# Performance work log

Hardware: AMD Instinct MI355X
Metric: run time of the kernel (lower is better)

The kernel has to match this reference:

```python
"""Two layers of a chunk-causal hybrid encoder trunk with parallel head groups.

Each layer applies a pre-RMSNorm and then ONE combined input projection whose columns are
partitioned among three token-mixer head groups:
  A: differential attention (4 heads, ALiBi, chunk-causal mask, per-head subln)
  B: forgetting attention (6 heads, cumulative log-forget-gate bias, per-frame causal)
  C: chunked attention over own + previous 8 chunks with a clipped relative-position bias (6 heads)
All attention heads use per-head QK RMS-norm. The head-group outputs are concatenated and sent
through ONE output projection into the residual. Then a pre-RMSNorm gated MLP with a causal
depthwise width-3 convolution between the up-projection and the activation, followed by a gated
per-layer input embedding (Gemma-3n style).

Inputs:  x (BATCH, SEQ, D_MODEL), p (DEPTH, BATCH, SEQ, PLE_DIM), plus per-layer weights.
Output:  (BATCH, SEQ, D_MODEL)
"""
import math
import jax, jax.numpy as jnp
from jax import lax
import numpy as np

D_MODEL = 1024
BATCH = 8
SEQ = 4096
DEPTH = 2

CHUNK = 64
Q_BLOCK = 128
HEAD_DIM = 64
H_DIFF = 4
H_FOX = 6
H_CHUNK = 6
N_PREV_CHUNKS = 8
REL_CLIP = 128
D_FF = 2816
CONV_WIDTH = 3
PLE_DIM = 256
EPS = 1e-6
NEG_INF = -1e30

W_DIFF = H_DIFF * HEAD_DIM
W_FOX = H_FOX * HEAD_DIM
W_CHUNK = H_CHUNK * HEAD_DIM
MIX_WIDTH = W_DIFF + W_FOX + W_CHUNK
IN_SIZES = (W_DIFF,) * 5 + (W_FOX,) * 3 + (H_FOX,) + (W_CHUNK,) * 3
IN_COLS = sum(IN_SIZES)
IN_SPLITS = tuple(int(c) for c in np.cumsum(IN_SIZES)[:-1])
ALIBI_SLOPES = tuple(2.0 ** (-8.0 * (h + 1) / H_DIFF) for h in range(H_DIFF))


def rms_norm(x, g):
    xf = x.astype(jnp.float32)
    y = xf * lax.rsqrt(jnp.mean(xf * xf, axis=-1, keepdims=True) + EPS)
    return (y * g.astype(jnp.float32)).astype(x.dtype)


def split_heads(t, n_heads):
    return t.reshape(t.shape[0], t.shape[1], n_heads, HEAD_DIM)


def query_blocks(q):
    b, s = q.shape[0], q.shape[1]
    q = q.reshape((b, s // Q_BLOCK, Q_BLOCK) + q.shape[2:])
    return jnp.swapaxes(q, 0, 1)


def merge_blocks(o):
    nb, b, qb, h, d = o.shape
    return jnp.swapaxes(o, 0, 1).reshape(b, nb * qb, h * d)


def diff_attention(q1, q2, k1, k2, v, lam, subln_g, lam_init):
    S = k1.shape[1]
    slopes = jnp.asarray(ALIBI_SLOPES, jnp.float32)
    kpos = jnp.arange(S)
    scale = HEAD_DIM ** -0.5

    def block(args):
        q1b, q2b, blk = args
        qpos = blk * Q_BLOCK + jnp.arange(Q_BLOCK)
        dist = jnp.abs(qpos[:, None] - kpos[None, :]).astype(jnp.float32)
        bias = -slopes[:, None, None] * dist
        allowed = (kpos[None, :] // CHUNK) <= (qpos[:, None] // CHUNK)

        def probs(qb, k):
            s = jnp.einsum('bqhd,bkhd->bhqk', qb, k).astype(jnp.float32) * scale + bias
            s = jnp.where(allowed, s, NEG_INF)
            return jax.nn.softmax(s, axis=-1)

        a = probs(q1b, k1) - lam * probs(q2b, k2)
        return jnp.einsum('bhqk,bkhd->bqhd', a.astype(v.dtype), v)

    nb = S // Q_BLOCK
    o = lax.map(block, (query_blocks(q1), query_blocks(q2), jnp.arange(nb)))
    o = rms_norm(o, subln_g) * (1.0 - lam_init)
    return merge_blocks(o)


def forgetting_attention(q, k, v, log_f):
    B, S, H, _ = q.shape
    F = jnp.cumsum(log_f, axis=1)
    F_k = jnp.transpose(F, (0, 2, 1))
    F_q = jnp.transpose(query_blocks(F), (0, 1, 3, 2))
    kpos = jnp.arange(S)
    scale = HEAD_DIM ** -0.5

    def block(args):
        qb, fq, blk = args
        qpos = blk * Q_BLOCK + jnp.arange(Q_BLOCK)
        s = jnp.einsum('bqhd,bkhd->bhqk', qb, k).astype(jnp.float32) * scale
        s = s + fq[..., None] - F_k[:, :, None, :]
        allowed = kpos[None, :] <= qpos[:, None]
        s = jnp.where(allowed, s, NEG_INF)
        pr = jax.nn.softmax(s, axis=-1)
        return jnp.einsum('bhqk,bkhd->bqhd', pr.astype(v.dtype), v)

    nb = S // Q_BLOCK
    o = lax.map(block, (query_blocks(q), F_q, jnp.arange(nb)))
    return merge_blocks(o)


def chunk_band(t):
    b, s, h, d = t.shape
    nc = s // CHUNK
    tc = t.reshape(b, nc, CHUNK, h, d)
    tp = jnp.pad(tc, ((0, 0), (N_PREV_CHUNKS, 0), (0, 0), (0, 0), (0, 0)))
    return jnp.concatenate([tp[:, j:j + nc] for j in range(N_PREV_CHUNKS + 1)], axis=2)


def chunk_attention(q, k, v, rel_table):
    B, S, H, d = q.shape
    nc = S // CHUNK
    band_len = (N_PREV_CHUNKS + 1) * CHUNK
    qc = q.reshape(B, nc, CHUNK, H, d)
    kb = chunk_band(k)
    vb = chunk_band(v)
    qq = np.arange(CHUNK)[:, None]
    kk = np.arange(band_len)[None, :]
    rel = N_PREV_CHUNKS * CHUNK + qq - kk
    idx = np.clip(rel, -REL_CLIP, REL_CLIP) + REL_CLIP
    bias = rel_table[:, idx].astype(jnp.float32)
    key_chunk = (jnp.arange(nc)[:, None] - N_PREV_CHUNKS
                 + (jnp.arange(band_len) // CHUNK)[None, :])
    valid = (key_chunk >= 0)[:, None, None, :]
    s = jnp.einsum('bcqhd,bckhd->bchqk', qc, kb).astype(jnp.float32) * (HEAD_DIM ** -0.5) + bias
    s = jnp.where(valid, s, NEG_INF)
    pr = jax.nn.softmax(s, axis=-1)
    o = jnp.einsum('bchqk,bckhd->bcqhd', pr.astype(v.dtype), vb)
    return o.reshape(B, S, H * d)


def conv_gated_mlp(h, w_up, conv_w, conv_b, w_down):
    u = h @ w_up
    S = u.shape[1]
    up = jnp.pad(u, ((0, 0), (CONV_WIDTH - 1, 0), (0, 0)))
    c = conv_b
    for j in range(CONV_WIDTH):
        c = c + conv_w[j] * up[:, j:j + S]
    gate, val = jnp.split(c, 2, axis=-1)
    return (jax.nn.silu(gate) * val) @ w_down


def setup_inputs(seed: int = 0) -> dict:
    key = jax.random.key(seed)
    ks = jax.random.split(key, 20)
    f32 = jnp.float32
    nrm = lambda k, shape, s: jax.random.normal(k, shape, f32) * s
    gain = lambda k, shape: 1.0 + 0.05 * jax.random.normal(k, shape, f32)
    return {
        "x": jax.random.normal(ks[0], (BATCH, SEQ, D_MODEL), f32),
        "p": jax.random.normal(ks[1], (DEPTH, BATCH, SEQ, PLE_DIM), f32),
        "ln_mix": gain(ks[2], (DEPTH, D_MODEL)),
        "w_in": nrm(ks[3], (DEPTH, D_MODEL, IN_COLS), D_MODEL ** -0.5),
        "qk_gain": gain(ks[4], (DEPTH, 6, HEAD_DIM)),
        "lam_params": nrm(ks[5], (DEPTH, 4, HEAD_DIM), 0.1),
        "subln_gain": gain(ks[6], (DEPTH, HEAD_DIM)),
        "fgate_bias": jax.random.uniform(ks[7], (DEPTH, H_FOX), f32, 1.0, 4.0),
        "rel_bias": nrm(ks[8], (DEPTH, H_CHUNK, 2 * REL_CLIP + 1), 0.1),
        "w_out": nrm(ks[9], (DEPTH, MIX_WIDTH, D_MODEL), MIX_WIDTH ** -0.5),
        "ln_ffn": gain(ks[10], (DEPTH, D_MODEL)),
        "w_up": nrm(ks[11], (DEPTH, D_MODEL, 2 * D_FF), D_MODEL ** -0.5),
        "conv_w": nrm(ks[12], (DEPTH, CONV_WIDTH, 2 * D_FF), CONV_WIDTH ** -0.5),
        "conv_b": nrm(ks[13], (DEPTH, 2 * D_FF), 0.02),
        "w_down": nrm(ks[14], (DEPTH, D_FF, D_MODEL), D_FF ** -0.5),
        "ln_ple": gain(ks[15], (DEPTH, D_MODEL)),
        "w_ple_gate": nrm(ks[16], (DEPTH, D_MODEL, D_MODEL), D_MODEL ** -0.5),
        "w_ple_proj": nrm(ks[17], (DEPTH, PLE_DIM, D_MODEL), PLE_DIM ** -0.5),
    }


def reference(x, p, ln_mix, w_in, qk_gain, lam_params, subln_gain, fgate_bias, rel_bias,
              w_out, ln_ffn, w_up, conv_w, conv_b, w_down, ln_ple, w_ple_gate, w_ple_proj):
    h = x
    for i in range(DEPTH):
        hn = rms_norm(h, ln_mix[i])
        z = hn @ w_in[i]
        (q1, q2, k1, k2, va, qf, kf, vf, fg, qc, kc, vc) = jnp.split(z, IN_SPLITS, axis=-1)
        g = qk_gain[i]
        q1 = rms_norm(split_heads(q1, H_DIFF), g[0])
        q2 = rms_norm(split_heads(q2, H_DIFF), g[0])
        k1 = rms_norm(split_heads(k1, H_DIFF), g[1])
        k2 = rms_norm(split_heads(k2, H_DIFF), g[1])
        va = split_heads(va, H_DIFF)
        lp = lam_params[i].astype(jnp.float32)
        lam_init = 0.8 - 0.6 * math.exp(-0.3 * i)
        lam = jnp.exp(jnp.sum(lp[0] * lp[1])) - jnp.exp(jnp.sum(lp[2] * lp[3])) + lam_init
        o_a = diff_attention(q1, q2, k1, k2, va, lam, subln_gain[i], lam_init)
        qf = rms_norm(split_heads(qf, H_FOX), g[2])
        kf = rms_norm(split_heads(kf, H_FOX), g[3])
        vf = split_heads(vf, H_FOX)
        log_f = jax.nn.log_sigmoid(fg.astype(jnp.float32) + fgate_bias[i].astype(jnp.float32))
        o_b = forgetting_attention(qf, kf, vf, log_f)
        qc = rms_norm(split_heads(qc, H_CHUNK), g[4])
        kc = rms_norm(split_heads(kc, H_CHUNK), g[5])
        vc = split_heads(vc, H_CHUNK)
        o_c = chunk_attention(qc, kc, vc, rel_bias[i])
        h = h + jnp.concatenate([o_a, o_b, o_c], axis=-1) @ w_out[i]
        h = h + conv_gated_mlp(rms_norm(h, ln_ffn[i]), w_up[i], conv_w[i], conv_b[i], w_down[i])
        gate = jax.nn.sigmoid(rms_norm(h, ln_ple[i]) @ w_ple_gate[i])
        h = h + (p[i] @ w_ple_proj[i]) * gate
    return h
```

## Files before the change

kernel.hip:

```cpp
#include <hip/hip_runtime.h>
#include <hip/hip_cooperative_groups.h>
#include <cstdio>
#include <cstdint>
namespace cg = cooperative_groups;

#define LAS __attribute__((address_space(3)))
typedef unsigned short bf16_t;
typedef short bf16x8 __attribute__((ext_vector_type(8)));
typedef short s16x4 __attribute__((ext_vector_type(4)));
typedef float f32x4 __attribute__((ext_vector_type(4)));
typedef float f32x16 __attribute__((ext_vector_type(16)));
typedef unsigned u32x4 __attribute__((ext_vector_type(4)));
typedef unsigned u32x2 __attribute__((ext_vector_type(2)));
typedef float f32x2_t __attribute__((ext_vector_type(2)));
typedef __bf16 bf16x2_t __attribute__((ext_vector_type(2)));

constexpr int NB = 8, SEQ = 4096, T = NB * SEQ, DM = 1024, ZP = 3584, DFF = 2816, UPN = 5632, PLED = 256, INC = 3590;
constexpr float EPS = 1e-6f, LOG2E = 1.4426950408889634f, C2 = 0.125f * 1.4426950408889634f;

constexpr size_t WS_CTL = 0;
constexpr size_t SZ_WIN = (size_t)ZP * DM * 2, SZ_WOUT = (size_t)DM * DM * 2, SZ_WUP = (size_t)UPN * DM * 2, SZ_WDN = (size_t)DM * DFF * 2, SZ_WGT = (size_t)DM * DM * 2, SZ_WPJ = (size_t)DM * PLED * 2;
constexpr size_t SZ_PB = (size_t)T * PLED * 2, SZ_HN = (size_t)T * DM * 2, SZ_Z = (size_t)T * ZP * 2, SZ_LOGF = (size_t)T * 6 * 4, SZ_EDGE = (size_t)128 * 22 * 1024 * 4;
constexpr size_t WS_WIN = 16384;
constexpr int CTL_Q = 3584;
// ... 50 lines not shown
    unsigned* bar; unsigned x;
    volatile LAS unsigned* st;
};

__device__ __forceinline__ XcdBarrier xcd_barrier_post(unsigned* bar, volatile LAS unsigned* st) {
    XcdBarrier b; b.bar = bar; b.x = xb_xcc_id(); b.st = st;
    if (threadIdx.x == 0) (void)xb_add(&bar[XB_XCNT(b.x)], 1u);
    return b;
}
__device__ __forceinline__ void xcd_barrier_complete(unsigned* bar, unsigned x, unsigned& nloc, unsigned& nx) {
    const unsigned G = gridDim.x * gridDim.y * gridDim.z;
    unsigned sum, cnt, mine, sp = 0u;
    for (;;) {
        sum = 0u; cnt = 0u; mine = 0u;
#pragma unroll
        for (unsigned j = 0; j < 16; ++j) { const unsigned c = xb_ld(&bar[XB_XCNT(j)]); sum += c; cnt += (c > 0u) ? 1u : 0u; mine = (j == x) ? c : mine; }
        if (sum == G) break;
        __builtin_amdgcn_s_sleep(1);
        if ((++sp & 255u) == 0u) { if (xb_ld(&bar[XB_TMO])) break; if (sp > XB_SPIN_CAP) { atomicAdd(&bar[XB_TMO], 1u); break; } }
    }
    nloc = mine > 0u ? mine : 1u; nx = cnt > 0u ? cnt : 1u;
}

__device__ __forceinline__ void xcd_barrier(const XcdBarrier& b, const bool xb_is_leader) {
    asm volatile("s_waitcnt vmcnt(0)" ::: "memory");
    __syncthreads();
    if (xb_is_leader) {
        unsigned* bar = b.bar;
        __builtin_amdgcn_s_waitcnt(0);
        unsigned nloc = b.st[0], nx = b.st[1];
        if (nloc == 0u) { xcd_barrier_complete(bar, b.x, nloc, nx); b.st[0] = nloc; b.st[1] = nx; }
        const unsigned old = xb_add(&bar[XB_XSUB(b.x)], 1u);
        const unsigned gen = old / nloc;
        if (old + 1u == (gen + 1u) * nloc) {
            __builtin_amdgcn_fence(__ATOMIC_RELEASE, "agent");
            asm volatile("s_waitcnt vmcnt(0)" ::: "memory");
            const unsigned og = xb_add(&bar[XB_TOP], 1u);
            const unsigned tg = og / nx;
            if (og + 1u == (tg + 1u) * nx) xb_add(&bar[XB_TOPGEN], 1u);
            else XB_SPIN(xb_ld(&bar[XB_TOPGEN]) == tg, bar);
            __builtin_amdgcn_fence(__ATOMIC_ACQUIRE, "agent");
            xb_add(&bar[XB_XGEN(b.x)], 1u);
            asm volatile("s_waitcnt vmcnt(0)" ::: "memory");
        } else {
            XB_SPIN(xb_ld(&bar[XB_XGEN(b.x)]) == gen, bar);
            __builtin_amdgcn_fence(__ATOMIC_ACQUIRE, "agent");
            asm volatile("s_waitcnt vmcnt(0)" ::: "memory");
        }
    }
    __syncthreads();
}
namespace pg8 {
#define PG8_LAS __attribute__((address_space(3)))
typedef unsigned short bf16_t;
typedef short bf16x8 __attribute__((ext_vector_type(8)));
typedef float f32x4 __attribute__((ext_vector_type(4)));
typedef unsigned u32x4 __attribute__((ext_vector_type(4)));
constexpr int BM = 256, BK = 64, HALF = 128, HTB = HALF * BK * 2  , STAGE_BYTES = 8 * HTB, NXCD = 8, WGM = 8;

__host__ __device__ __forceinline__ int lds_byte(int r, int c) { const int st = (r >> 4) * 2 + (c >> 5), rr = r & 15, cc = c & 31, ob = rr * 64 + cc * 2; return st * 1024 + (ob ^ (((ob >> 9) & 1) << 5)); }
__host__ __device__ __forceinline__ void stage_rc(int b, int& R, int& C) { const int st = b / 1024, sb = b % 1024, swz = sb ^ (((sb >> 9) & 1) << 5); R = (st >> 1) * 16 + swz / 64; C = (st & 1) * 32 + (swz % 64) / 2; }
__host__ __device__ __forceinline__ int perm32(int rho) { const int n = rho >> 4, i = rho & 15; return 8 * (i >> 2) + 4 * n + (i & 3); }

struct Unit { int pm, pn; };
struct Gemm { const bf16_t* A; const bf16_t* Bt; int M, N, K; };

struct StaticOrder {
    int nM, nN, nwg, G, c;
    __host__ __device__ void init(int M, int N, int G_, int c_) { nM = M / BM; nN = N / BM; nwg = nM * nN; G = G_; c = c_; }
    __host__ __device__ bool next(int i, Unit& u) const {
        const long L = (long)i * G + c; if (L >= nwg) return false;
        int wgid = (int)L; { const int q = nwg / NXCD, r = nwg % NXCD, xcd = wgid % NXCD, off = wgid / NXCD; wgid = (xcd < r ? xcd * (q + 1) : r * (q + 1) + (xcd - r) * q) + off; }
        const int nig = WGM * nN, gid = wgid / nig, fm = gid * WGM, gsz = (nM - fm) < WGM ? (nM - fm) : WGM;
        u.pm = fm + ((wgid % nig) % gsz); u.pn = (wgid % nig) / gsz; return true;
    }
    __device__ __forceinline__ void a_ready(const Unit&) const {}
    __device__ __forceinline__ void done(const Unit&) const {}
};

#define BPERM(v, srclane) __builtin_bit_cast(float, __builtin_amdgcn_ds_bpermute((srclane) << 2, __builtin_bit_cast(int, (float)(v))))
#define PG8_EPI_BAR() do { asm volatile("s_waitcnt lgkmcnt(0)" ::: "memory"); __builtin_amdgcn_s_barrier(); asm volatile("" ::: "memory"); } while (0)

struct EpiQKV {
    static constexpr bool PERM = true, AFTER_DRAIN = false, WANTS_NEXT = false;
    bf16_t* Z; const float* gain;
    __device__ __forceinline__ void operator()(const f32x4 (&acc)[2][2][4][2], const Unit& u, int wr, int wc, int fr_in, int fq_in) const {
        int fr = fr_in, fq = fq_in; asm volatile("" : "+v"(fr), "+v"(fq));
        const int G = 4 * u.pn + wc;
        int gi; float sc = 1.f;
        if (G < 8) { gi = 0; sc = C2; } else if (G < 16) gi = 1; else if (G < 20) gi = -1; else if (G < 26) { gi = 2; sc = C2; } else if (G < 32) gi = 3;
        else if (G < 38) gi = -1; else if (G < 44) { gi = 4; sc = C2; } else if (G < 50) gi = 5; else gi = -1;
        f32x4 g[2][2];
#pragma unroll
        for (int bj = 0; bj < 2; ++bj) { g[bj][0] = (f32x4){1.f, 1.f, 1.f, 1.f}; g[bj][1] = g[bj][0]; }
        if (gi >= 0) {
#pragma unroll
            for (int bj = 0; bj < 2; ++bj) { const float* gp = gain + gi * 64 + 32 * bj + 8 * fq; g[bj][0] = *(const f32x4*)gp * sc; g[bj][1] = *(const f32x4*)(gp + 4) * sc; }
        }
        bf16_t* zb = Z + (size_t)(u.pm * BM + wr * 64 + fr) * ZP + u.pn * BM + wc * 64 + 8 * fq;
#pragma unroll
        for (int ai = 0; ai < 2; ++ai)
#pragma unroll
            for (int m = 0; m < 4; ++m) {
                float rstd = 1.f;
                if (gi >= 0) {
                    float s = 0.f;
#pragma unroll
                    for (int bj = 0; bj < 2; ++bj) { const f32x4 x0 = acc[ai][bj][m][0], x1 = acc[ai][bj][m][1];
                        s += (x0[0] * x0[0] + x0[1] * x0[1]) + (x0[2] * x0[2] + x0[3] * x0[3]) + (x1[0] * x1[0] + x1[1] * x1[1]) + (x1[2] * x1[2] + x1[3] * x1[3]); }
                    s = xor32_sum(xor16_sum(s));
                    rstd = fast_rsq(s * (1.0f / 64.0f) + EPS);
                }
#pragma unroll
                for (int bj = 0; bj < 2; ++bj) {
                    const f32x4 v0 = acc[ai][bj][m][0] * g[bj][0] * rstd, v1 = acc[ai][bj][m][1] * g[bj][1] * rstd;
                    u32x4 w; w.x = pk2(v0[0], v0[1]); w.y = pk2(v0[2], v0[3]); w.z = pk2(v1[0], v1[1]); w.w = pk2(v1[2], v1[3]);
                    *(u32x4*)(zb + (size_t)(ai * 128 + m * 16) * ZP + 32 * bj) = w;
                }
            }
    }
};

struct EpiPlain {
    static constexpr bool PERM = true, AFTER_DRAIN = false, WANTS_NEXT = false;
    bf16_t* Z;
    __device__ __forceinline__ void operator()(const f32x4 (&acc)[2][2][4][2], const Unit& u, int wr, int wc, int fr_in, int fq_in) const {
        int fr = fr_in, fq = fq_in; asm volatile("" : "+v"(fr), "+v"(fq));
#pragma unroll
        for (int ai = 0; ai < 2; ++ai)
#pragma unroll
            for (int m = 0; m < 4; ++m)
#pragma unroll
                for (int bj = 0; bj < 2; ++bj) {
                    const f32x4 v0 = acc[ai][bj][m][0], v1 = acc[ai][bj][m][1];
                    u32x4 w; w.x = pk2(v0[0], v0[1]); w.y = pk2(v0[2], v0[3]); w.z = pk2(v1[0], v1[1]); w.w = pk2(v1[2], v1[3]);
                    *(u32x4*)(Z + (size_t)(u.pm * BM + ai * 128 + wr * 64 + m * 16 + fr) * ZP + u.pn * BM + bj * HALF + wc * 32 + 8 * fq) = w;
                }
    }
};

#define BF16_LO(w) __uint_as_float((w) << 16)
#define BF16_HI(w) __uint_as_float((w) & 0xffff0000u)
struct EpiResid {
    static constexpr bool PERM = true, AFTER_DRAIN = false, WANTS_NEXT = false;
    const float* xbase; bf16_t* hb; u64_t* rsq;
    __device__ __forceinline__ void operator()(const f32x4 (&acc)[2][2][4][2], const Unit& u, int wr, int wc, int fr_in, int fq_in) const {
        int fr = fr_in, fq = fq_in; asm volatile("" : "+v"(fr), "+v"(fq));
#pragma unroll
        for (int ai = 0; ai < 2; ++ai)
#pragma unroll
            for (int m = 0; m < 4; ++m) {
                const int row = u.pm * BM + ai * 128 + wr * 64 + m * 16 + fr;
                float s = 0.f;
#pragma unroll
                for (int bj = 0; bj < 2; ++bj) {
                    const size_t off = (size_t)row * DM + u.pn * BM + bj * HALF + wc * 32 + 8 * fq;
                    f32x4 b0, b1;
                    if (xbase) { b0 = *(const f32x4*)(xbase + off); b1 = *(const f32x4*)(xbase + off + 4); }
                    else { const u32x4 q = *(const u32x4*)(hb + off);
                        b0 = (f32x4){BF16_LO(q.x), BF16_HI(q.x), BF16_LO(q.y), BF16_HI(q.y)}; b1 = (f32x4){BF16_LO(q.z), BF16_HI(q.z), BF16_LO(q.w), BF16_HI(q.w)}; }
                    const f32x4 h0 = b0 + acc[ai][bj][m][0], h1 = b1 + acc[ai][bj][m][1];
                    u32x4 w; w.x = pk2(h0[0], h0[1]); w.y = pk2(h0[2], h0[3]); w.z = pk2(h1[0], h1[1]); w.w = pk2(h1[2], h1[3]);
                    *(u32x4*)(hb + off) = w;
                    s += (h0[0] * h0[0] + h0[1] * h0[1]) + (h0[2] * h0[2] + h0[3] * h0[3]) + (h1[0] * h1[0] + h1[1] * h1[1]) + (h1[2] * h1[2] + h1[3] * h1[3]);
                }
                s = xor32_sum(xor16_sum(s));
                if (fq == 0) atomicAdd(rsq + row, (u64_t)(s * 16777216.0f));
                if (m == 3) asm volatile("" ::: "memory");
            }
    }
};

struct EpiSig {
    static constexpr bool PERM = true, AFTER_DRAIN = false, WANTS_NEXT = false;
    bf16_t* SG; const u64_t* rsq;
    __device__ __forceinline__ void operator()(const f32x4 (&acc)[2][2][4][2], const Unit& u, int wr, int wc, int fr_in, int fq_in) const {
        int fr = fr_in, fq = fq_in; asm volatile("" : "+v"(fr), "+v"(fq));
#pragma unroll
        for (int ai = 0; ai < 2; ++ai)
#pragma unroll
            for (int m = 0; m < 4; ++m) {
                const int row = u.pm * BM + ai * 128 + wr * 64 + m * 16 + fr;
                const float rs = row_rstd(rsq, row);
#pragma unroll
                for (int bj = 0; bj < 2; ++bj) {
                    const size_t off = (size_t)row * DM + u.pn * BM + bj * HALF + wc * 32 + 8 * fq;
                    const f32x4 a = acc[ai][bj][m][0] * rs, b = acc[ai][bj][m][1] * rs;
                    u32x4 w; w.x = pk2(sigmoidf_(a[0]), sigmoidf_(a[1])); w.y = pk2(sigmoidf_(a[2]), sigmoidf_(a[3]));
                    w.z = pk2(sigmoidf_(b[0]), sigmoidf_(b[1])); w.w = pk2(sigmoidf_(b[2]), sigmoidf_(b[3]));
                    *(u32x4*)(SG + off) = w;
                }
                asm volatile("" ::: "memory");
            }
    }
};

struct EpiMulAdd {
    static constexpr bool PERM = true, AFTER_DRAIN = false, WANTS_NEXT = false;
    const bf16_t* SG; bf16_t* hb; float* outf;
    __device__ __forceinline__ void operator()(const f32x4 (&acc)[2][2][4][2], const Unit& u, int wr, int wc, int fr_in, int fq_in) const {
        int fr = fr_in, fq = fq_in; asm volatile("" : "+v"(fr), "+v"(fq));
#pragma unroll
        for (int ai = 0; ai < 2; ++ai)
#pragma unroll
            for (int m = 0; m < 4; ++m)
#pragma unroll
                for (int bj = 0; bj < 2; ++bj) {
                    const size_t off = (size_t)(u.pm * BM + ai * 128 + wr * 64 + m * 16 + fr) * DM + u.pn * BM + bj * HALF + wc * 32 + 8 * fq;
                    const u32x4 s = *(const u32x4*)(SG + off), q = *(const u32x4*)(hb + off);
                    const f32x4 s0 = {BF16_LO(s.x), BF16_HI(s.x), BF16_LO(s.y), BF16_HI(s.y)}, s1 = {BF16_LO(s.z), BF16_HI(s.z), BF16_LO(s.w), BF16_HI(s.w)};
                    const f32x4 b0 = {BF16_LO(q.x), BF16_HI(q.x), BF16_LO(q.y), BF16_HI(q.y)}, b1 = {BF16_LO(q.z), BF16_HI(q.z), BF16_LO(q.w), BF16_HI(q.w)};
                    const f32x4 h0 = b0 + acc[ai][bj][m][0] * s0, h1 = b1 + acc[ai][bj][m][1] * s1;
                    if (outf) { *(f32x4*)(outf + off) = h0; *(f32x4*)(outf + off + 4) = h1; }
                    else { u32x4 w; w.x = pk2(h0[0], h0[1]); w.y = pk2(h0[2], h0[3]); w.z = pk2(h1[0], h1[1]); w.w = pk2(h1[2], h1[3]); *(u32x4*)(hb + off) = w; }
                    if (bj == 1 && (m & 1)) asm volatile("" ::: "memory");
                }
    }
};

struct EpiUp {
    static constexpr bool PERM = false, AFTER_DRAIN = false, WANTS_NEXT = true;
    bf16_t* A; const float* cw; const float* cb; float* edge; PG8_LAS float* xr; const u64_t* rsq; PG8_LAS float* prm; PG8_LAS float* rsd;
    __device__ __forceinline__ float ldp(int j, int pn) const { const int gv = j >> 9, tap = (j >> 7) & 3, col = gv * DFF + 128 * pn + (j & 127); return tap < 3 ? cw[tap * UPN + col] : cb[col]; }
    __device__ __forceinline__ void run(const f32x4 (&acc)[2][2][4][2], const Unit& u, const Unit& nxt, bool has_next, int ui, int wr, int wc, int fr_in, int fq_in) const {
        int fr = fr_in, fq = fq_in; asm volatile("" : "+v"(fr), "+v"(fq));
        const int tid = (wr * 4 + wc) * 64 + fq * 16 + fr;
        const int slot = ui & 1;
        if (ui == 0) {
            prm[slot * 1024 + tid] = ldp(tid, u.pn); prm[slot * 1024 + tid + 512] = ldp(tid + 512, u.pn);
            if (tid < 256) rsd[slot * 256 + tid] = row_rstd(rsq, u.pm * BM + tid);
            PG8_EPI_BAR();
        }
        float nx0 = 0.f, nx1 = 0.f, nrs = 1.f;
        if (has_next) { nx0 = ldp(tid, nxt.pn); nx1 = ldp(tid + 512, nxt.pn); if (tid < 256) nrs = rsq_sum(rsq, nxt.pm * BM + tid); }
        float* eg = edge + (size_t)(u.pm * 22 + u.pn) * 1024;
        float rs[2][4];
#pragma unroll
        for (int ai = 0; ai < 2; ++ai)
#pragma unroll
            for (int m = 0; m < 4; ++m) rs[ai][m] = rsd[slot * 256 + ai * 128 + wr * 64 + m * 16 + fr];
#pragma unroll
        for (int bj = 0; bj < 2; ++bj)
#pragma unroll
            for (int n = 0; n < 2; ++n) {
                const int colt = bj * 128 + wc * 32 + n * 16 + 4 * fq;
                if (fr >= 14) {
                    *(PG8_LAS f32x4*)(xr + ((0 + wr) * 2 + (fr - 14)) * 256 + colt) = acc[0][bj][3][n] * rs[0][3];
                    *(PG8_LAS f32x4*)(xr + ((2 + wr) * 2 + (fr - 14)) * 256 + colt) = acc[1][bj][3][n] * rs[1][3];
                    if (wr == 1) *(f32x4*)(eg + (2 + fr - 14) * 256 + colt) = acc[1][bj][3][n] * rs[1][3];
                }
                if (wr == 0 && fr < 2) *(f32x4*)(eg + fr * 256 + colt) = acc[0][bj][0][n] * rs[0][0];
            }
        PG8_EPI_BAR();
#pragma unroll
        for (int n = 0; n < 2; ++n) {
            const int cl = wc * 32 + n * 16 + 4 * fq, ch = u.pn * 128 + cl;
            const PG8_LAS float* pp = prm + slot * 1024 + cl;
            const f32x4 wg0 = *(const PG8_LAS f32x4*)(pp), wg1 = *(const PG8_LAS f32x4*)(pp + 128), wg2 = *(const PG8_LAS f32x4*)(pp + 256), bg = *(const PG8_LAS f32x4*)(pp + 384);
            const f32x4 wv0 = *(const PG8_LAS f32x4*)(pp + 512), wv1 = *(const PG8_LAS f32x4*)(pp + 640), wv2 = *(const PG8_LAS f32x4*)(pp + 768), bv = *(const PG8_LAS f32x4*)(pp + 896);
#pragma unroll
            for (int ai = 0; ai < 2; ++ai) {
                const int grp = 2 * ai + wr;
                f32x4 pg = {0.f, 0.f, 0.f, 0.f}, pv = {0.f, 0.f, 0.f, 0.f};
                if (grp > 0 && fr >= 14) { pg = *(const PG8_LAS f32x4*)(xr + ((grp - 1) * 2 + (fr - 14)) * 256 + cl); pv = *(const PG8_LAS f32x4*)(xr + ((grp - 1) * 2 + (fr - 14)) * 256 + 128 + cl); }
#pragma unroll
                for (int m = 0; m < 4; ++m) {
                    const f32x4 vg = acc[ai][0][m][n] * rs[ai][m], vv = acc[ai][1][m][n] * rs[ai][m];
                    f32x4 p1g, p2g, p1v, p2v;
#pragma unroll
                    for (int i = 0; i < 4; ++i) {
                        p1g[i] = DPPF(fr == 15 ? pg[i] : vg[i], 0x121); p2g[i] = DPPF(fr >= 14 ? pg[i] : vg[i], 0x122);
                        p1v[i] = DPPF(fr == 15 ? pv[i] : vv[i], 0x121); p2v[i] = DPPF(fr >= 14 ? pv[i] : vv[i], 0x122);
                    }
                    const f32x4 cgt = bg + wg0 * p2g + wg1 * p1g + wg2 * vg, cvl = bv + wv0 * p2v + wv1 * p1v + wv2 * vv;
                    float a[4];
#pragma unroll
                    for (int i = 0; i < 4; ++i) a[i] = cgt[i] * sigmoidf_(cgt[i]) * cvl[i];
                    u32x2 w; w.x = pk2(a[0], a[1]); w.y = pk2(a[2], a[3]);
                    *(u32x2*)(A + (size_t)(u.pm * BM + ai * 128 + wr * 64 + m * 16 + fr) * DFF + ch) = w;
                    pg = vg; pv = vv;
                }
            }
        }
        if (has_next) {
            prm[(slot ^ 1) * 1024 + tid] = nx0; prm[(slot ^ 1) * 1024 + tid + 512] = nx1;
            if (tid < 256) rsd[(slot ^ 1) * 256 + tid] = fast_rsq(nrs * (1.0f / DM) + EPS);
        }
    }
};
template <class Epi, class Sched, bool ALIGN_EPI = false, bool SP2 = false>
__device__ __forceinline__ void gemm_phase(PG8_LAS unsigned char* lds, const Gemm g, const Sched& S, const Epi& E, const int tid_arg) {
    int tid_l = tid_arg; asm volatile("" : "+v"(tid_l));
    const int tid = tid_l, wid = __builtin_amdgcn_readfirstlane(tid >> 6), lane = tid & 63, wr = wid >> 2, wc = wid & 3, fr = lane & 15, fq = lane >> 4;
    const int K = g.K, nt = K / BK;
    unsigned voffA[2], voffB[2];
#pragma unroll
    for (int i = 0; i < 2; ++i) { int R, C; stage_rc(tid * 16 + i * 8192, R, C); const int Rb = Epi::PERM ? ((R & ~31) + perm32(R & 31)) : R;
        voffA[i] = (unsigned)(R * K + C) * 2u; voffB[i] = (unsigned)(Rb * K + C) * 2u; }
    const size_t kstep = (size_t)(BK * 2);
    const size_t hstep = (size_t)HALF * K * 2;
    const size_t tstep = 2 * hstep;
    const unsigned ldsw = (unsigned)wid * 1024u;
    const int aoff = lds_byte(wr * 64 + fr, fq * 8), boff = lds_byte(wc * 32 + fr, fq * 8);
#define PG8_SA(b, h) (((b) * 2 + (h)) * HTB)
#define PG8_SB(b, h) ((4 + (b) * 2 + (h)) * HTB)
#define PG8_STAGE(bufoff, gbase, voff) do { _Pragma("unroll") for (int _i = 0; _i < 2; ++_i) \
        __builtin_amdgcn_global_load_lds((const unsigned*)((const char*)(gbase) + (voff)[_i]), (PG8_LAS unsigned*)(lds + (bufoff) + ldsw + _i * 8192), 16, 0, 0); } while (0)
#define PG8_LDA(dst, b, h) do { _Pragma("unroll") for (int m = 0; m < 4; ++m) _Pragma("unroll") for (int k = 0; k < 2; ++k) dst[m][k] = *(const PG8_LAS bf16x8*)(lds + PG8_SA(b, h) + aoff + m * 2048 + k * 1024); } while (0)
#define PG8_LDB(dst, b, h) do { _Pragma("unroll") for (int n = 0; n < 2; ++n) _Pragma("unroll") for (int k = 0; k < 2; ++k) dst[n][k] = *(const PG8_LAS bf16x8*)(lds + PG8_SB(b, h) + boff + n * 2048 + k * 1024); } while (0)
#define PG8_MMA(ai, bj, At, Bt) do { __builtin_amdgcn_s_setprio(1); _Pragma("unroll") for (int m = 0; m < 4; ++m) _Pragma("unroll") for (int n = 0; n < 2; ++n) _Pragma("unroll") for (int k = 0; k < 2; ++k) \
        acc[ai][bj][m][n] = __builtin_amdgcn_mfma_f32_16x16x32_bf16(Bt[n][k], At[m][k], acc[ai][bj][m][n], 0, 0, 0); __builtin_amdgcn_s_setprio(0); } while (0)
#define PG8_WAIT_V(n) asm volatile("s_waitcnt vmcnt(" #n ")" ::: "memory")
#define PG8_WAIT_L(n) asm volatile("s_waitcnt lgkmcnt(" #n ")" ::: "memory")
#define PG8_BAR __builtin_amdgcn_s_barrier()
#define PG8_SCHED __builtin_amdgcn_sched_barrier(0)
    Unit cur, nxt; int ui = 0;
    if (!S.next(0, cur)) return;
    f32x4 acc[2][2][4][2];
#pragma unroll
    for (int a = 0; a < 2; ++a)
#pragma unroll
        for (int b = 0; b < 2; ++b)
#pragma unroll
            for (int m = 0; m < 4; ++m)
#pragma unroll
                for (int n = 0; n < 2; ++n) acc[a][b][m][n] = (f32x4){0.f, 0.f, 0.f, 0.f};
    bf16x8 At[4][2], B0[2][2], B1[2][2];
    const char* cA = (const char*)g.A + (size_t)cur.pm * tstep; const char* cB = (const char*)g.Bt + (size_t)cur.pn * tstep;
    S.a_ready(cur);
    if constexpr (SP2) {
        PG8_STAGE(PG8_SB(0, 0), cB, voffB); PG8_STAGE(PG8_SB(0, 1), cB + hstep, voffB); PG8_STAGE(PG8_SA(0, 0), cA, voffA); PG8_STAGE(PG8_SA(0, 1), cA + hstep, voffA);
        if (wr == 1) PG8_BAR;
        PG8_WAIT_V(2); PG8_BAR;
        PG8_STAGE(PG8_SB(1, 0), cB + kstep, voffB); PG8_STAGE(PG8_SA(1, 0), cA + kstep, voffA); PG8_STAGE(PG8_SB(1, 1), cB + hstep + kstep, voffB);
        PG8_WAIT_V(6); PG8_BAR;
    } else {
        PG8_STAGE(PG8_SB(0, 0), cB, voffB); PG8_STAGE(PG8_SA(0, 0), cA, voffA); PG8_STAGE(PG8_SB(0, 1), cB + hstep, voffB); PG8_STAGE(PG8_SA(0, 1), cA + hstep, voffA);
        if (wr == 1) PG8_BAR;
        PG8_WAIT_V(4); PG8_BAR;
        PG8_STAGE(PG8_SB(1, 0), cB + kstep, voffB); PG8_STAGE(PG8_SA(1, 0), cA + kstep, voffA); PG8_STAGE(PG8_SB(1, 1), cB + hstep + kstep, voffB);
        PG8_WAIT_V(6); PG8_BAR;
    }
    for (;;) {
        const bool has_next = S.next(ui + 1, nxt);
        const char* nA = has_next ? (const char*)g.A + (size_t)nxt.pm * tstep : cA; const char* nB = has_next ? (const char*)g.Bt + (size_t)nxt.pn * tstep : cB;
        for (int t = 0; t < nt; t += 2) {
            const bool last = (t == nt - 2);
            const char* a1 = cA + (size_t)(t + 1) * kstep;
            const char* a2 = last ? nA : cA + (size_t)(t + 2) * kstep; const char* b2 = last ? nB : cB + (size_t)(t + 2) * kstep;
            const char* a3 = a2 + kstep; const char* b3 = b2 + kstep;
            if (last && has_next) S.a_ready(nxt);
            if constexpr (SP2) {
            PG8_LDB(B0, 0, 0); PG8_LDB(B1, 0, 1); PG8_SCHED; PG8_LDA(At, 0, 0); PG8_STAGE(PG8_SA(1, 1), a1 + hstep, voffA);
            PG8_WAIT_V(8); PG8_WAIT_L(0); PG8_BAR; PG8_MMA(0, 0, At, B0); PG8_MMA(0, 1, At, B1); PG8_BAR; PG8_SCHED;
            PG8_LDA(At, 0, 1); PG8_STAGE(PG8_SB(0, 0), b2, voffB); PG8_STAGE(PG8_SB(0, 1), b2 + hstep, voffB); PG8_STAGE(PG8_SA(0, 0), a2, voffA);
            PG8_WAIT_V(8); PG8_WAIT_L(0); PG8_BAR; PG8_MMA(1, 0, At, B0); PG8_MMA(1, 1, At, B1); PG8_BAR; PG8_SCHED;
            PG8_LDB(B0, 1, 0); PG8_LDB(B1, 1, 1); PG8_SCHED; PG8_LDA(At, 1, 0); PG8_STAGE(PG8_SA(0, 1), a2 + hstep, voffA);
            PG8_WAIT_V(8); PG8_WAIT_L(0); PG8_BAR; PG8_MMA(0, 0, At, B0); PG8_MMA(0, 1, At, B1); PG8_BAR; PG8_SCHED;
            PG8_LDA(At, 1, 1); PG8_STAGE(PG8_SB(1, 0), b3, voffB); PG8_STAGE(PG8_SB(1, 1), b3 + hstep, voffB); PG8_STAGE(PG8_SA(1, 0), a3, voffA);
            PG8_WAIT_V(8); PG8_WAIT_L(0); PG8_BAR; PG8_MMA(1, 0, At, B0); PG8_MMA(1, 1, At, B1); PG8_BAR; PG8_SCHED;
            } else {
            PG8_LDB(B0, 0, 0); PG8_SCHED; PG8_LDA(At, 0, 0); PG8_STAGE(PG8_SA(1, 1), a1 + hstep, voffA);
            PG8_WAIT_L(8); PG8_BAR; PG8_WAIT_L(0); PG8_MMA(0, 0, At, B0); PG8_BAR; PG8_SCHED;
            PG8_LDB(B1, 0, 1); PG8_STAGE(PG8_SB(0, 0), b2, voffB);
            PG8_BAR; PG8_WAIT_L(0); PG8_MMA(0, 1, At, B1); PG8_BAR;
            PG8_LDA(At, 0, 1); PG8_STAGE(PG8_SA(0, 0), a2, voffA);
            PG8_BAR; PG8_WAIT_L(0); PG8_MMA(1, 0, At, B0); PG8_BAR; PG8_SCHED;
            PG8_STAGE(PG8_SB(0, 1), b2 + hstep, voffB);
            PG8_WAIT_V(6); PG8_BAR; PG8_MMA(1, 1, At, B1); PG8_BAR;
            PG8_LDB(B0, 1, 0); PG8_SCHED; PG8_LDA(At, 1, 0); PG8_STAGE(PG8_SA(0, 1), a2 + hstep, voffA);
            PG8_WAIT_L(8); PG8_BAR; PG8_WAIT_L(0); PG8_MMA(0, 0, At, B0); PG8_BAR; PG8_SCHED;
            PG8_LDB(B1, 1, 1); PG8_STAGE(PG8_SB(1, 0), b3, voffB);
            PG8_BAR; PG8_WAIT_L(0); PG8_MMA(0, 1, At, B1); PG8_BAR;
            PG8_LDA(At, 1, 1); PG8_STAGE(PG8_SA(1, 0), a3, voffA);
            PG8_BAR; PG8_WAIT_L(0); PG8_MMA(1, 0, At, B0); PG8_BAR; PG8_SCHED;
            PG8_STAGE(PG8_SB(1, 1), b3 + hstep, voffB);
            PG8_WAIT_V(6); PG8_BAR; PG8_MMA(1, 1, At, B1); PG8_BAR;
            }
        }
        if constexpr (ALIGN_EPI) { if (wr == 0) PG8_BAR; }
        if constexpr (!Epi::AFTER_DRAIN) { if constexpr (Epi::WANTS_NEXT) E.run(acc, cur, nxt, has_next, ui, wr, wc, fr, fq); else E(acc, cur, wr, wc, fr, fq); S.done(cur); }
// ... 26 lines not shown
}
}
template <int MODE> __device__ __forceinline__ int srccol(int n) {
    if (MODE == 1) {
        const int ct = n & 255, lg = (n & ~255) + ((ct >> 5) & 3) * 64 + (ct >> 7) * 32 + (ct & 31);
        return lg < 2432 ? lg : lg + 6; }
    if (MODE == 2) { const int pn = n >> 8, j = n & 255; return j < 128 ? 128 * pn + j : DFF + 128 * pn + (j - 128); }
    return n;
}
template <int MODE> __device__ __forceinline__ void transpose_item(const float* W, int K, int Nsrc, int Ndst, bf16_t* WT, LAS float* scr, int item, int lane, const float* kgain = nullptr) {
    const int nblk = Ndst / 32, kb = item / nblk, nb = item % nblk, k0 = 64 * kb, n0 = 32 * nb;
    const int sc = srccol<MODE>(n0 + (lane & 31));
#pragma unroll
    for (int i = 0; i < 32; ++i) { const int kk = 2 * i + (lane >> 5); scr[kk * 33 + (lane & 31)] = W[(size_t)(k0 + kk) * Nsrc + sc] * (kgain ? kgain[k0 + kk] : 1.0f); }
    asm volatile("s_waitcnt lgkmcnt(0)" ::: "memory");
    const int c = lane & 7;
#pragma unroll
    for (int j = 0; j < 4; ++j) { const int n = (lane >> 3) + 8 * j; const LAS float* s = scr + (8 * c) * 33 + n;
        u32x4 o; o.x = pk2(s[0 * 33], s[1 * 33]); o.y = pk2(s[2 * 33], s[3 * 33]); o.z = pk2(s[4 * 33], s[5 * 33]); o.w = pk2(s[6 * 33], s[7 * 33]);
        *(u32x4*)(WT + (size_t)(n0 + n) * K + k0 + 8 * c) = o; }
    asm volatile("s_waitcnt lgkmcnt(0)" ::: "memory");
}

template <bool FG, bool BIN = false> __device__ __forceinline__ void norm_phase(const float* hin, const float* gain, bf16_t* out, const float* win, const float* fbias, float* logf, int gw, int NGW, int lane) {
    float g[16];
#pragma unroll
    for (int i = 0; i < 2; ++i) { const int c0 = 8 * (lane + 64 * i); const f32x4 a = *(const f32x4*)(gain + c0), b = *(const f32x4*)(gain + c0 + 4);
        g[8 * i + 0] = a[0]; g[8 * i + 1] = a[1]; g[8 * i + 2] = a[2]; g[8 * i + 3] = a[3]; g[8 * i + 4] = b[0]; g[8 * i + 5] = b[1]; g[8 * i + 6] = b[2]; g[8 * i + 7] = b[3]; }
    float wf[6][16]; float fb[6];
    if (FG) {
#pragma unroll
        for (int i = 0; i < 2; ++i)
#pragma unroll
            for (int e = 0; e < 8; ++e) { const float* wp = win + (size_t)(8 * (lane + 64 * i) + e) * INC + 2432;
#pragma unroll
                for (int j = 0; j < 6; ++j) wf[j][8 * i + e] = wp[j] * g[8 * i + e]; }
#pragma unroll
        for (int j = 0; j < 6; ++j) fb[j] = fbias[j];
    }
    f32x4 nx[4];
    const bf16_t* hbin = (const bf16_t*)hin;
#define NORM_LD(rowi) do { _Pragma("unroll") for (int i = 0; i < 2; ++i) { const int c0 = 8 * (lane + 64 * i); \
        if (BIN) { const u32x4 q_ = *(const u32x4*)(hbin + (size_t)(rowi) * DM + c0); \
            nx[2 * i] = (f32x4){__uint_as_float(q_.x << 16), __uint_as_float(q_.x & 0xffff0000u), __uint_as_float(q_.y << 16), __uint_as_float(q_.y & 0xffff0000u)}; \
            nx[2 * i + 1] = (f32x4){__uint_as_float(q_.z << 16), __uint_as_float(q_.z & 0xffff0000u), __uint_as_float(q_.w << 16), __uint_as_float(q_.w & 0xffff0000u)}; } \
        else { nx[2 * i] = *(const f32x4*)(hin + (size_t)(rowi) * DM + c0); nx[2 * i + 1] = *(const f32x4*)(hin + (size_t)(rowi) * DM + c0 + 4); } } } while (0)
    if (gw < T) NORM_LD(gw);
    for (int row = gw; row < T; row += NGW) {
        float x[16];
#pragma unroll
        for (int i = 0; i < 4; ++i) { x[4 * i + 0] = nx[i][0]; x[4 * i + 1] = nx[i][1]; x[4 * i + 2] = nx[i][2]; x[4 * i + 3] = nx[i][3]; }
        if (row + NGW < T) NORM_LD(row + NGW);
        float ss = 0.f;
#pragma unroll
        for (int e = 0; e < 16; ++e) ss += x[e] * x[e];
        ss = wave_sum(ss);
        const float rstd = fast_rsq(ss * (1.0f / DM) + EPS);
#pragma unroll
        for (int i = 0; i < 2; ++i) { u32x4 w;
            w.x = pk2(x[8 * i + 0] * rstd * g[8 * i + 0], x[8 * i + 1] * rstd * g[8 * i + 1]); w.y = pk2(x[8 * i + 2] * rstd * g[8 * i + 2], x[8 * i + 3] * rstd * g[8 * i + 3]);
            w.z = pk2(x[8 * i + 4] * rstd * g[8 * i + 4], x[8 * i + 5] * rstd * g[8 * i + 5]); w.w = pk2(x[8 * i + 6] * rstd * g[8 * i + 6], x[8 * i + 7] * rstd * g[8 * i + 7]);
            *(u32x4*)(out + (size_t)row * DM + 8 * (lane + 64 * i)) = w; }
        if (FG) {
            float mine = 0.f;
#pragma unroll
            for (int j = 0; j < 6; ++j) { float d = 0.f;
#pragma unroll
                for (int e = 0; e < 16; ++e) d += x[e] * wf[j][e];
                d = wave_sum(d) * rstd + fb[j];
                if (lane == j) mine = d; }
            if (lane < 6) { const float v = mine; logf[(size_t)row * 6 + lane] = fminf(v, 0.f) - log1pf(expf(-fabsf(v))); }
        }
    }
}

__device__ __forceinline__ void scan_unit(const float* logf, float* F2, int bh, LAS double* sd, int tid) {
    const int b = bh / 6, h = bh % 6;
    const float* src = logf + (size_t)b * SEQ * 6 + h;
    double loc[8]; double run = 0.0;
#pragma unroll
    for (int i = 0; i < 8; ++i) { run += (double)src[(size_t)(8 * tid + i) * 6]; loc[i] = run; }
    sd[tid] = run;
    __syncthreads();
    if (tid < 64) {
        double v[8], tot = 0.0;
#pragma unroll
        for (int k = 0; k < 8; ++k) { v[k] = tot; tot += sd[8 * tid + k]; }
        double inc = tot;
#pragma unroll
        for (int o = 1; o < 64; o <<= 1) {
            const int src = (tid >= o) ? tid - o : tid;
            const unsigned long long u_ = __builtin_bit_cast(unsigned long long, inc);
            const unsigned lo_ = (unsigned)__builtin_amdgcn_ds_bpermute(src << 2, (int)(unsigned)u_), hi_ = (unsigned)__builtin_amdgcn_ds_bpermute(src << 2, (int)(unsigned)(u_ >> 32));
            const double up = __builtin_bit_cast(double, ((unsigned long long)hi_ << 32) | lo_);
            if (tid >= o) inc += up;
        }
        const double base = inc - tot;
#pragma unroll
        for (int k = 0; k < 8; ++k) sd[8 * tid + k] = base + v[k];
    }
    __syncthreads();
    const double off = sd[tid];
#pragma unroll
    for (int i = 0; i < 8; ++i) F2[(size_t)bh * SEQ + 8 * tid + i] = (float)((off + loc[i]) * 1.4426950408889634);
    __syncthreads();
}

__device__ __forceinline__ void fix_rows(bf16_t* A, const float* edge, const float* cw, const float* cb, int pm, int tid) {
    const bool hasprev = (pm & 15) != 0;
#pragma unroll
    for (int it_ = 0; it_ < 6; ++it_) {
        const int ch = tid + 512 * it_; if (ch >= DFF) break;
        const int pn = ch >> 7, ci = ch & 127;
        const float* E = edge + (size_t)(pm * 22 + pn) * 1024;
        const float* P = hasprev ? edge + (size_t)((pm - 1) * 22 + pn) * 1024 : E;
        float c0[2], c1[2];
#pragma unroll
        for (int gv = 0; gv < 2; ++gv) {
            const int col = gv * 128 + ci, cc = gv * DFF + ch;
            const float u0 = E[col], u1 = E[256 + col], p254 = hasprev ? P[512 + col] : 0.f, p255 = hasprev ? P[768 + col] : 0.f;
            const float w0 = cw[cc], w1 = cw[UPN + cc], w2 = cw[2 * UPN + cc], bb = cb[cc];
            c0[gv] = bb + w0 * p254 + w1 * p255 + w2 * u0; c1[gv] = bb + w0 * p255 + w1 * u0 + w2 * u1;
        }
        const float a0 = c0[0] * sigmoidf_(c0[0]) * c0[1], a1 = c1[0] * sigmoidf_(c1[0]) * c1[1];
        A[(size_t)(pm * 256) * DFF + ch] = (bf16_t)(pk2(a0, 0.f) & 0xffffu);
        A[(size_t)(pm * 256 + 1) * DFF + ch] = (bf16_t)(pk2(a1, 0.f) & 0xffffu);
    }
}

struct AttnCtx { const bf16_t* Z; bf16_t* O; const float* F2; const float* rel; const float* subln; float lam, oml, Mb0, Mb1, Mb2; };
__device__ __forceinline__ int crow(int r, int hi) { return (r & 3) + 8 * (r >> 2) + 4 * hi; }
#define MFMA32(a, b, c) __builtin_amdgcn_mfma_f32_32x32x16_bf16((a), (b), (c), 0, 0, 0)
typedef short v4i16_t __attribute__((ext_vector_type(4)));
__device__ __forceinline__ s16x4 vtr(const LAS unsigned char* p) { return __builtin_bit_cast(s16x4, __builtin_amdgcn_ds_read_tr16_b64_v4i16((LAS v4i16_t*)p)); }

constexpr int AL_K = 0, AL_V = 32768, AL_F = 65536, AL_REL = 66560, AL_WS = 68608, AL_U = 69632;

template <int TYPE> __device__ __forceinline__ void attn_unit(const AttnCtx& C, int b, int h, int qb, LAS unsigned char* lds, int tid_in, unsigned* counter) {
    int tid = tid_in; asm volatile("" : "+v"(tid));
    const int lane = tid & 63, w = __builtin_amdgcn_readfirstlane(tid >> 6), r32 = lane & 31, hi = lane >> 5;
    const int cq = 4 * qb + (w >> 1);
    const float sl2 = (TYPE == 0) ? exp2f(-2.0f * (float)(h + 1)) * LOG2E : 0.f;
    const float dmax = (TYPE == 0) ? (160.0f + C.Mb0) / sl2 : 0.f;
    int t0 = 0; const int t1 = 4 * qb + 4;
    if (TYPE == 2) t0 = (4 * qb - 8 > 0) ? 4 * qb - 8 : 0;
    if (TYPE == 0) { const float num = (float)(256 * qb - 63) - dmax; if (num >= 0.f) t0 = (int)(num * (1.0f / 64.0f)) + 1; }
    int tfirst = 0;
    if (TYPE == 1) {
        const float* f2t = C.F2 + (size_t)(b * 6 + h) * SEQ;
        const float fend = f2t[64 * lane + 63];
        const float fq_unit = f2t[256 * qb], fq_wave = f2t[256 * qb + 32 * w];
        const unsigned long long need_u = __ballot(fq_unit - fend > -160.0f), need_w = __ballot(fq_wave - fend > -160.0f);
        t0 = need_u ? (int)__builtin_ctzll(need_u) : 0; tfirst = need_w ? (int)__builtin_ctzll(need_w) : 0;
        if (t0 > 4 * qb) t0 = 4 * qb;
    }
    t0 &= ~1;
    const int sq = 256 * qb + 32 * w + r32;
    const size_t rowb = (size_t)b * SEQ;
    LAS unsigned char* Kb = lds + AL_K; LAS unsigned char* Vb = lds + AL_V;
    LAS float* Fb = (LAS float*)(lds + AL_F); LAS float* relb = (LAS float*)(lds + AL_REL); LAS float* wscr = (LAS float*)(lds + AL_WS) + w * 32;
    constexpr int NPASS = (TYPE == 0) ? 2 : 1;
    unsigned nclaim = 0u;
    const float Mb = (TYPE == 0) ? C.Mb0 : (TYPE == 1) ? C.Mb1 : C.Mb2;
    const int kwoff = w * 1024 + lane * 16, vwoff = ((tid & 7) >> 2) * 4096 + (tid >> 3) * 64 + (tid & 3) * 16;
    const int vb0 = ((lane >> 4) & 1) * 32 + (lane & 3) * 8 + (4 * hi + ((lane & 15) >> 2)) * 64;
    f32x16 o[2], o1[2];
    if (TYPE == 2) { for (int i = tid; i < 257; i += 512) relb[i] = C.rel[h * 257 + i] * LOG2E; }
#pragma unroll
    for (int pass = 0; pass < NPASS; ++pass) {
        int qcol, kcol, vcol;
        if (TYPE == 0) { qcol = pass * 256 + 64 * h; kcol = 512 + pass * 256 + 64 * h; vcol = 1024 + 64 * h; }
        else if (TYPE == 1) { qcol = 1280 + 64 * h; kcol = 1664 + 64 * h; vcol = 2048 + 64 * h; }
        else { qcol = 2432 + 64 * h; kcol = 2816 + 64 * h; vcol = 3200 + 64 * h; }
        const bf16_t* Qp = C.Z + (rowb + sq) * ZP + qcol + 8 * hi;
        bf16x8 qr[4];
#pragma unroll
        for (int d0 = 0; d0 < 4; ++d0) qr[d0] = *(const bf16x8*)(Qp + 16 * d0);
        float cinit = -Mb;
        const float* f2p = C.F2 + (size_t)(b * 6 + h) * SEQ;
        if (TYPE == 1) cinit += f2p[sq];
        f32x16 cvec, zvec;
#pragma unroll
        for (int r = 0; r < 16; ++r) { cvec[r] = cinit; zvec[r] = 0.f; }
#pragma unroll
        for (int r = 0; r < 16; ++r) { o[0][r] = 0.f; o[1][r] = 0.f; }
// ... 327 lines not shown
```

Baseline: 2.854 ms.

## Permute up-proj A rows so conv neighbors share lanes; simplify forget-gate scan

Adds a PERMA row permutation on the A operand of the up-projection GEMM, so each lane holds four consecutive sequence rows in its m registers. The causal width-3 depthwise conv can then take previous rows from registers, with only one cross-lane DPP shuffle per group instead of per-m shuffles, and the chunk-edge rows are stored to LDS and global from a single lane row. The forget-gate cumulative scan replaces the 64-lane double-precision bpermute scan with 8 serial 64-element segment scans plus per-thread offset adds. The serial scan cuts cross-lane traffic but lengthens a serial path, and the row remapping touches GEMM load addressing and output indexing.

```diff
diff --git a/kernel.hip b/kernel.hip
--- a/kernel.hip
+++ b/kernel.hip
@@ -156,7 +156,7 @@
 #define PG8_EPI_BAR() do { asm volatile("s_waitcnt lgkmcnt(0)" ::: "memory"); __builtin_amdgcn_s_barrier(); asm volatile("" ::: "memory"); } while (0)
 
 struct EpiQKV {
-    static constexpr bool PERM = true, AFTER_DRAIN = false, WANTS_NEXT = false;
+    static constexpr bool PERM = true, AFTER_DRAIN = false, WANTS_NEXT = false, PERMA = false;
     bf16_t* Z; const float* gain;
     __device__ __forceinline__ void operator()(const f32x4 (&acc)[2][2][4][2], const Unit& u, int wr, int wc, int fr_in, int fq_in) const {
         int fr = fr_in, fq = fq_in; asm volatile("" : "+v"(fr), "+v"(fq));
@@ -196,7 +196,7 @@
 };
 
 struct EpiPlain {
-    static constexpr bool PERM = true, AFTER_DRAIN = false, WANTS_NEXT = false;
+    static constexpr bool PERM = true, AFTER_DRAIN = false, WANTS_NEXT = false, PERMA = false;
     bf16_t* Z;
     __device__ __forceinline__ void operator()(const f32x4 (&acc)[2][2][4][2], const Unit& u, int wr, int wc, int fr_in, int fq_in) const {
         int fr = fr_in, fq = fq_in; asm volatile("" : "+v"(fr), "+v"(fq));
@@ -216,7 +216,7 @@
 #define BF16_LO(w) __uint_as_float((w) << 16)
 #define BF16_HI(w) __uint_as_float((w) & 0xffff0000u)
 struct EpiResid {
-    static constexpr bool PERM = true, AFTER_DRAIN = false, WANTS_NEXT = false;
+    static constexpr bool PERM = true, AFTER_DRAIN = false, WANTS_NEXT = false, PERMA = false;
     const float* xbase; bf16_t* hb; u64_t* rsq;
     __device__ __forceinline__ void operator()(const f32x4 (&acc)[2][2][4][2], const Unit& u, int wr, int wc, int fr_in, int fq_in) const {
         int fr = fr_in, fq = fq_in; asm volatile("" : "+v"(fr), "+v"(fq));
@@ -246,7 +246,7 @@
 };
 
 struct EpiSig {
-    static constexpr bool PERM = true, AFTER_DRAIN = false, WANTS_NEXT = false;
+    static constexpr bool PERM = true, AFTER_DRAIN = false, WANTS_NEXT = false, PERMA = false;
     bf16_t* SG; const u64_t* rsq;
     __device__ __forceinline__ void operator()(const f32x4 (&acc)[2][2][4][2], const Unit& u, int wr, int wc, int fr_in, int fq_in) const {
         int fr = fr_in, fq = fq_in; asm volatile("" : "+v"(fr), "+v"(fq));
@@ -270,7 +270,7 @@
 };
 
 struct EpiMulAdd {
-    static constexpr bool PERM = true, AFTER_DRAIN = false, WANTS_NEXT = false;
+    static constexpr bool PERM = true, AFTER_DRAIN = false, WANTS_NEXT = false, PERMA = false;
     const bf16_t* SG; bf16_t* hb; float* outf;
     __device__ __forceinline__ void operator()(const f32x4 (&acc)[2][2][4][2], const Unit& u, int wr, int wc, int fr_in, int fq_in) const {
         int fr = fr_in, fq = fq_in; asm volatile("" : "+v"(fr), "+v"(fq));
@@ -293,9 +293,10 @@
 };
 
 struct EpiUp {
-    static constexpr bool PERM = false, AFTER_DRAIN = false, WANTS_NEXT = true;
+    static constexpr bool PERM = false, AFTER_DRAIN = false, WANTS_NEXT = true, PERMA = true;
     bf16_t* A; const float* cw; const float* cb; float* edge; PG8_LAS float* xr; const u64_t* rsq; PG8_LAS float* prm; PG8_LAS float* rsd;
     __device__ __forceinline__ float ldp(int j, int pn) const { const int gv = j >> 9, tap = (j >> 7) & 3, col = gv * DFF + 128 * pn + (j & 127); return tap < 3 ? cw[tap * UPN + col] : cb[col]; }
+#define DPPO(oldv, v, ctrl) __builtin_bit_cast(float, __builtin_amdgcn_update_dpp(__builtin_bit_cast(int, (float)(oldv)), __builtin_bit_cast(int, (float)(v)), (ctrl), 0xf, 0xf, false))
     __device__ __forceinline__ void run(const f32x4 (&acc)[2][2][4][2], const Unit& u, const Unit& nxt, bool has_next, int ui, int wr, int wc, int fr_in, int fq_in) const {
         int fr = fr_in, fq = fq_in; asm volatile("" : "+v"(fr), "+v"(fq));
         const int tid = (wr * 4 + wc) * 64 + fq * 16 + fr;
@@ -312,20 +313,24 @@
 #pragma unroll
         for (int ai = 0; ai < 2; ++ai)
 #pragma unroll
-            for (int m = 0; m < 4; ++m) rs[ai][m] = rsd[slot * 256 + ai * 128 + wr * 64 + m * 16 + fr];
+            for (int m = 0; m < 4; ++m) rs[ai][m] = rsd[slot * 256 + ai * 128 + wr * 64 + 4 * fr + m];
 #pragma unroll
         for (int bj = 0; bj < 2; ++bj)
 #pragma unroll
             for (int n = 0; n < 2; ++n) {
                 const int colt = bj * 128 + wc * 32 + n * 16 + 4 * fq;
-                if (fr >= 14) {
-                    *(PG8_LAS f32x4*)(xr + ((0 + wr) * 2 + (fr - 14)) * 256 + colt) = acc[0][bj][3][n] * rs[0][3];
-                    *(PG8_LAS f32x4*)(xr + ((2 + wr) * 2 + (fr - 14)) * 256 + colt) = acc[1][bj][3][n] * rs[1][3];
-                    if (wr == 1) *(f32x4*)(eg + (2 + fr - 14) * 256 + colt) = acc[1][bj][3][n] * rs[1][3];
-                }
-                if (wr == 0 && fr < 2) *(f32x4*)(eg + fr * 256 + colt) = acc[0][bj][0][n] * rs[0][0];
+                if (fr == 15) {
+                    *(PG8_LAS f32x4*)(xr + ((0 + wr) * 2 + 0) * 256 + colt) = acc[0][bj][2][n] * rs[0][2]; *(PG8_LAS f32x4*)(xr + ((0 + wr) * 2 + 1) * 256 + colt) = acc[0][bj][3][n] * rs[0][3];
+                    *(PG8_LAS f32x4*)(xr + ((2 + wr) * 2 + 0) * 256 + colt) = acc[1][bj][2][n] * rs[1][2]; *(PG8_LAS f32x4*)(xr + ((2 + wr) * 2 + 1) * 256 + colt) = acc[1][bj][3][n] * rs[1][3];
+                    if (wr == 1) { *(f32x4*)(eg + 2 * 256 + colt) = acc[1][bj][2][n] * rs[1][2]; *(f32x4*)(eg + 3 * 256 + colt) = acc[1][bj][3][n] * rs[1][3]; }
+                }
+                if (wr == 0 && fr == 0) { *(f32x4*)(eg + colt) = acc[0][bj][0][n] * rs[0][0]; *(f32x4*)(eg + 256 + colt) = acc[0][bj][1][n] * rs[0][1]; }
             }
         PG8_EPI_BAR();
+#pragma unroll
+        for (int ai = 0; ai < 2; ++ai)
+#pragma unroll
+            for (int m = 0; m < 4; ++m) asm volatile("" : "+v"(rs[ai][m]));
 #pragma unroll
         for (int n = 0; n < 2; ++n) {
             const int cl = wc * 32 + n * 16 + 4 * fq, ch = u.pn * 128 + cl;
@@ -335,25 +340,31 @@
 #pragma unroll
             for (int ai = 0; ai < 2; ++ai) {
                 const int grp = 2 * ai + wr;
-                f32x4 pg = {0.f, 0.f, 0.f, 0.f}, pv = {0.f, 0.f, 0.f, 0.f};
-                if (grp > 0 && fr >= 14) { pg = *(const PG8_LAS f32x4*)(xr + ((grp - 1) * 2 + (fr - 14)) * 256 + cl); pv = *(const PG8_LAS f32x4*)(xr + ((grp - 1) * 2 + (fr - 14)) * 256 + 128 + cl); }
+                f32x4 hg2 = {0.f, 0.f, 0.f, 0.f}, hg3 = hg2, hv2 = hg2, hv3 = hg2;
+                if (grp > 0 && fr == 0) { const PG8_LAS float* xp = xr + ((grp - 1) * 2) * 256 + cl;
+                    hg2 = *(const PG8_LAS f32x4*)(xp); hg3 = *(const PG8_LAS f32x4*)(xp + 256); hv2 = *(const PG8_LAS f32x4*)(xp + 128); hv3 = *(const PG8_LAS f32x4*)(xp + 256 + 128); }
+                f32x4 pg2, pg1, pv2, pv1;
+                {
+                    const f32x4 g2 = acc[ai][0][2][n] * rs[ai][2], g3 = acc[ai][0][3][n] * rs[ai][3], v2 = acc[ai][1][2][n] * rs[ai][2], v3 = acc[ai][1][3][n] * rs[ai][3];
+#pragma unroll
+                    for (int i = 0; i < 4; ++i) {
+                        float a0 = g2[i], a1 = g3[i], a2 = v2[i], a3 = v3[i];
+                        asm volatile("" : "+v"(a0), "+v"(a1), "+v"(a2), "+v"(a3));
+                        const float t0 = DPPF(a0, 0x111), t1 = DPPF(a1, 0x111), t2 = DPPF(a2, 0x111), t3 = DPPF(a3, 0x111);
+                        pg2[i] = t0 + hg2[i]; pg1[i] = t1 + hg3[i]; pv2[i] = t2 + hv2[i]; pv1[i] = t3 + hv3[i]; }
+                }
 #pragma unroll
                 for (int m = 0; m < 4; ++m) {
-                    const f32x4 vg = acc[ai][0][m][n] * rs[ai][m], vv = acc[ai][1][m][n] * rs[ai][m];
-                    f32x4 p1g, p2g, p1v, p2v;
-#pragma unroll
-                    for (int i = 0; i < 4; ++i) {
-                        p1g[i] = DPPF(fr == 15 ? pg[i] : vg[i], 0x121); p2g[i] = DPPF(fr >= 14 ? pg[i] : vg[i], 0x122);
-                        p1v[i] = DPPF(fr == 15 ? pv[i] : vv[i], 0x121); p2v[i] = DPPF(fr >= 14 ? pv[i] : vv[i], 0x122);
-                    }
-                    const f32x4 cgt = bg + wg0 * p2g + wg1 * p1g + wg2 * vg, cvl = bv + wv0 * p2v + wv1 * p1v + wv2 * vv;
+                    const f32x4 gc = acc[ai][0][m][n] * rs[ai][m], vc = acc[ai][1][m][n] * rs[ai][m];
+                    const f32x4 cgt = bg + wg0 * pg2 + wg1 * pg1 + wg2 * gc, cvl = bv + wv0 * pv2 + wv1 * pv1 + wv2 * vc;
                     float a[4];
 #pragma unroll
                     for (int i = 0; i < 4; ++i) a[i] = cgt[i] * sigmoidf_(cgt[i]) * cvl[i];
                     u32x2 w; w.x = pk2(a[0], a[1]); w.y = pk2(a[2], a[3]);
-                    *(u32x2*)(A + (size_t)(u.pm * BM + ai * 128 + wr * 64 + m * 16 + fr) * DFF + ch) = w;
-                    pg = vg; pv = vv;
-                }
+                    *(u32x2*)(A + (size_t)(u.pm * BM + ai * 128 + wr * 64 + 4 * fr + m) * DFF + ch) = w;
+                    pg2 = pg1; pg1 = gc; pv2 = pv1; pv1 = vc;
+                }
+                asm volatile("" ::: "memory");
             }
         }
         if (has_next) {
@@ -370,7 +381,8 @@
     unsigned voffA[2], voffB[2];
 #pragma unroll
     for (int i = 0; i < 2; ++i) { int R, C; stage_rc(tid * 16 + i * 8192, R, C); const int Rb = Epi::PERM ? ((R & ~31) + perm32(R & 31)) : R;
-        voffA[i] = (unsigned)(R * K + C) * 2u; voffB[i] = (unsigned)(Rb * K + C) * 2u; }
+        const int Ra = Epi::PERMA ? ((R & ~63) + 4 * (R & 15) + ((R >> 4) & 3)) : R;
+        voffA[i] = (unsigned)(Ra * K + C) * 2u; voffB[i] = (unsigned)(Rb * K + C) * 2u; }
     const size_t kstep = (size_t)(BK * 2);
     const size_t hstep = (size_t)HALF * K * 2;
     const size_t tstep = 2 * hstep;
@@ -563,25 +575,11 @@
     for (int i = 0; i < 8; ++i) { run += (double)src[(size_t)(8 * tid + i) * 6]; loc[i] = run; }
     sd[tid] = run;
     __syncthreads();
-    if (tid < 64) {
-        double v[8], tot = 0.0;
-#pragma unroll
-        for (int k = 0; k < 8; ++k) { v[k] = tot; tot += sd[8 * tid + k]; }
-        double inc = tot;
-#pragma unroll
-        for (int o = 1; o < 64; o <<= 1) {
-            const int src = (tid >= o) ? tid - o : tid;
-            const unsigned long long u_ = __builtin_bit_cast(unsigned long long, inc);
-            const unsigned lo_ = (unsigned)__builtin_amdgcn_ds_bpermute(src << 2, (int)(unsigned)u_), hi_ = (unsigned)__builtin_amdgcn_ds_bpermute(src << 2, (int)(unsigned)(u_ >> 32));
-            const double up = __builtin_bit_cast(double, ((unsigned long long)hi_ << 32) | lo_);
-            if (tid >= o) inc += up;
-        }
-        const double base = inc - tot;
-#pragma unroll
-        for (int k = 0; k < 8; ++k) sd[8 * tid + k] = base + v[k];
-    }
+    if (tid < 8) { double r = 0.0; for (int k = 0; k < 64; ++k) { const double v = sd[tid * 64 + k]; sd[tid * 64 + k] = r; r += v; } sd[512 + tid] = r; }
     __syncthreads();
-    const double off = sd[tid];
+    double off = sd[tid];
+#pragma unroll
+    for (int s = 0; s < 8; ++s) if (s < (tid >> 6)) off += sd[512 + s];
 #pragma unroll
     for (int i = 0; i < 8; ++i) F2[(size_t)bh * SEQ + 8 * tid + i] = (float)((off + loc[i]) * 1.4426950408889634);
     __syncthreads();
```

Result: no change. 2.846 ms (-0.3%).
